# Optimization experiments

Hardware: AMD Instinct MI355X
Metric: run time of the kernel (lower is better)

The kernel has to match this reference:

```python
"""Hybrid decoder layer: conditioned macaron SwiGLU FFNs around a parallel-branch token mixer.

One layer (DEPTH layers in general), all mixers causal:
  h = x + 0.5 * gate1(c) * SwiGLU_1(adaLN_1(RMSNorm(x), c))
  u = adaLN_2(RMSNorm(h), c)
  [q_sb,k_sb,v_sb | q_dn,k_dn,v_dn,z_dn,b_dn,a_dn | r_sb,r_dn] = u @ W_in   (one combined projection)
  y_sb = Up_sb(StickBreakingAttention(QKNorm(q_sb), QKNorm(k_sb), v_sb))   (8 heads x 64)
  y_dn = Up_dn(GatedDeltaNet(conv+silu(q,k,v), beta, decay, out-gate z))     (4 heads x 128)
  h = h + gate2(c) * W_out(sigmoid(r_sb) * y_sb + sigmoid(r_dn) * y_dn)
  out = h + 0.5 * gate3(c) * SwiGLU_2(adaLN_3(RMSNorm(h), c))
Inputs: x (BATCH, SEQ, D_MODEL), c (BATCH, D_MODEL), per-layer weights stacked on a leading DEPTH axis.
Output: (BATCH, SEQ, D_MODEL).
"""
import jax, jax.numpy as jnp
from jax import lax
import numpy as np

D_MODEL = 1024
BATCH = 8
SEQ = 2048
DEPTH = 1

SB_HEADS = 8
SB_HEAD_DIM = 64
SB_BLOCK = 128
DN_HEADS = 4
DN_KEY_DIM = 128
DN_VALUE_DIM = 128
DN_CONV = 4
DN_CHUNK = 64
D_FF = 2816
N_MOD = 9
EPS = 1e-6

SB_W = SB_HEADS * SB_HEAD_DIM
DN_QK_W = DN_HEADS * DN_KEY_DIM
DN_V_W = DN_HEADS * DN_VALUE_DIM
IN_SPLITS = (SB_W, SB_W, SB_W, DN_QK_W, DN_QK_W, DN_V_W, DN_V_W, DN_HEADS, DN_HEADS, D_MODEL, D_MODEL)
IN_WIDTH = 3 * SB_W + 2 * DN_QK_W + 2 * DN_V_W + 2 * DN_HEADS + 2 * D_MODEL


def rms_norm(x, gain):
    xf = x.astype(jnp.float32)
    y = xf * lax.rsqrt(jnp.mean(xf * xf, axis=-1, keepdims=True) + EPS)
    return (y * gain.astype(jnp.float32)).astype(x.dtype)


def l2_norm(x):
    xf = x.astype(jnp.float32)
    return xf * lax.rsqrt(jnp.sum(xf * xf, axis=-1, keepdims=True) + EPS)


def modulate(x, shift, scale):
    return x * (1.0 + scale) + shift


def swiglu(u, w_in, w_out):
    a, b = jnp.split(u @ w_in, 2, axis=-1)
    return (jax.nn.silu(a) * b) @ w_out


def causal_depthwise_conv(x, w):
    k = w.shape[0]
    return lax.conv_general_dilated(
        x, w[:, None, :].astype(x.dtype), window_strides=(1,), padding=[(k - 1, 0)],
        dimension_numbers=("NWC", "WIO", "NWC"), feature_group_count=x.shape[-1])


def stick_breaking_attention(q, k, v):
    seq = q.shape[2]
    scale = SB_HEAD_DIM ** -0.5
    outs = []
    for blk in range(seq // SB_BLOCK):
        start = blk * SB_BLOCK
        end = start + SB_BLOCK
        qb = q[:, :, start:end]
        kb = k[:, :, :end]
        vb = v[:, :, :end]
        z = jnp.einsum("bhqd,bhkd->bhqk", qb, kb, preferred_element_type=jnp.float32) * scale
        t_pos = start + jnp.arange(SB_BLOCK)[:, None]
        s_pos = jnp.arange(end)[None, :]
        causal = s_pos < t_pos
        log_beta = jax.nn.log_sigmoid(z)
        log_keep = jnp.where(causal, jax.nn.log_sigmoid(-z), 0.0)
        later = lax.cumsum(log_keep, axis=3, reverse=True) - log_keep
        w = jnp.where(causal, jnp.exp(log_beta + later), 0.0)
        outs.append(jnp.einsum("bhqk,bhkd->bhqd", w.astype(v.dtype), vb))
    return jnp.concatenate(outs, axis=2)


def gated_delta_rule_chunked(q, k, v, g, beta):
    bsz, seq, nh, dk = q.shape
    dv = v.shape[-1]
    c = DN_CHUNK
    n = seq // c
    f32 = jnp.float32
    q = q.astype(f32) * (dk ** -0.5)
    chunk = lambda a: a.astype(f32).transpose(0, 2, 1, 3).reshape(bsz, nh, n, c, a.shape[-1])
    q, k, v = chunk(q), chunk(k), chunk(v)
    g = jnp.cumsum(g.astype(f32).transpose(0, 2, 1).reshape(bsz, nh, n, c), axis=-1)
    beta = beta.astype(f32).transpose(0, 2, 1).reshape(bsz, nh, n, c)
    kb = k * beta[..., None]
    vb = v * beta[..., None]
    incl = jnp.tril(jnp.ones((c, c), dtype=bool))
    strict = jnp.tril(jnp.ones((c, c), dtype=bool), -1)
    diff = g[..., :, None] - g[..., None, :]
    decay = jnp.where(incl, jnp.exp(jnp.where(incl, diff, 0.0)), 0.0)
    lower = jnp.where(strict, jnp.einsum("bhnid,bhnjd->bhnij", kb, k) * decay, 0.0)
    rhs = jnp.concatenate([vb, kb * jnp.exp(g)[..., None]], axis=-1)
    sol = lax.linalg.triangular_solve(lower, rhs, left_side=True, lower=True, unit_diagonal=True)
    u, w = sol[..., :dv], sol[..., dv:]
    a_qk = jnp.where(incl, jnp.einsum("bhnid,bhnjd->bhnij", q, k) * decay, 0.0)

    def step(state, inp):
        q_c, k_c, u_c, w_c, g_c, a_c = inp
        v_new = u_c - jnp.matmul(w_c, state)
        o = jnp.matmul(q_c * jnp.exp(g_c)[..., None], state) + jnp.matmul(a_c, v_new)
        g_last = g_c[..., -1]
        k_dec = k_c * jnp.exp(g_last[..., None] - g_c)[..., None]
        state = state * jnp.exp(g_last)[..., None, None] + jnp.einsum("bhcd,bhce->bhde", k_dec, v_new)
        return state, o

    xs = tuple(jnp.moveaxis(a, 2, 0) for a in (q, k, u, w, g, a_qk))
    state0 = jnp.zeros((bsz, nh, dk, dv), f32)
    _, o = lax.scan(step, state0, xs)
    o = jnp.moveaxis(o, 0, 2).reshape(bsz, nh, seq, dv)
    return o.transpose(0, 2, 1, 3)


def hybrid_mixer(u, w_in, g_q_sb, g_k_sb, w_conv, a_log, dt_bias, g_dn_out, w_up_sb, w_up_dn, w_out):
    bsz, seq, _ = u.shape
    offsets = [int(o) for o in np.cumsum(IN_SPLITS)[:-1]]
    (q_sb, k_sb, v_sb, q_dn, k_dn, v_dn, z_dn, b_dn, a_dn, r_sb, r_dn) = jnp.split(u @ w_in, offsets, axis=-1)

    to_heads = lambda t: t.reshape(bsz, seq, SB_HEADS, SB_HEAD_DIM)
    q_a = rms_norm(to_heads(q_sb), g_q_sb).transpose(0, 2, 1, 3)
    k_a = rms_norm(to_heads(k_sb), g_k_sb).transpose(0, 2, 1, 3)
    v_a = to_heads(v_sb).transpose(0, 2, 1, 3)
    y_sb = stick_breaking_attention(q_a, k_a, v_a)
    y_sb = y_sb.transpose(0, 2, 1, 3).reshape(bsz, seq, SB_W) @ w_up_sb

    qkv = jax.nn.silu(causal_depthwise_conv(jnp.concatenate([q_dn, k_dn, v_dn], axis=-1), w_conv))
    q_b, k_b, v_b = jnp.split(qkv, [DN_QK_W, 2 * DN_QK_W], axis=-1)
    q_b = l2_norm(q_b.reshape(bsz, seq, DN_HEADS, DN_KEY_DIM))
    k_b = l2_norm(k_b.reshape(bsz, seq, DN_HEADS, DN_KEY_DIM))
    v_b = v_b.reshape(bsz, seq, DN_HEADS, DN_VALUE_DIM)
    beta = jax.nn.sigmoid(b_dn.astype(jnp.float32))
    g = -jnp.exp(a_log.astype(jnp.float32)) * jax.nn.softplus(a_dn.astype(jnp.float32) + dt_bias.astype(jnp.float32))
    o = gated_delta_rule_chunked(q_b, k_b, v_b, g, beta)
    o = rms_norm(o, g_dn_out) * jax.nn.silu(z_dn.reshape(bsz, seq, DN_HEADS, DN_VALUE_DIM).astype(jnp.float32))
    y_dn = o.reshape(bsz, seq, DN_V_W).astype(u.dtype) @ w_up_dn

    merged = jax.nn.sigmoid(r_sb) * y_sb + jax.nn.sigmoid(r_dn) * y_dn
    return merged @ w_out


def setup_inputs(seed: int = 0) -> dict:
    key = jax.random.key(seed)
    ks = jax.random.split(key, 24)
    nrm = lambda k, shape, fan_in: jax.random.normal(k, shape, jnp.float32) * (fan_in ** -0.5)
    gain = lambda k, shape: 1.0 + 0.02 * jax.random.normal(k, shape, jnp.float32)
    dt = jnp.exp(jax.random.uniform(ks[14], (DEPTH, DN_HEADS), jnp.float32, np.log(1e-3), np.log(1e-1)))
    return {
        "x": jax.random.normal(ks[0], (BATCH, SEQ, D_MODEL), jnp.float32),
        "c": jax.random.normal(ks[1], (BATCH, D_MODEL), jnp.float32),
        "w_ada": nrm(ks[2], (DEPTH, D_MODEL, N_MOD * D_MODEL), D_MODEL),
        "b_ada": 0.02 * jax.random.normal(ks[3], (DEPTH, N_MOD * D_MODEL), jnp.float32),
        "g_ffn1": gain(ks[4], (DEPTH, D_MODEL)),
        "w_ffn1_in": nrm(ks[5], (DEPTH, D_MODEL, 2 * D_FF), D_MODEL),
        "w_ffn1_out": nrm(ks[6], (DEPTH, D_FF, D_MODEL), D_FF),
        "g_mix": gain(ks[7], (DEPTH, D_MODEL)),
        "w_in": nrm(ks[8], (DEPTH, D_MODEL, IN_WIDTH), D_MODEL),
        "g_q_sb": gain(ks[9], (DEPTH, SB_HEAD_DIM)),
        "g_k_sb": gain(ks[10], (DEPTH, SB_HEAD_DIM)),
        "w_conv": nrm(ks[11], (DEPTH, DN_CONV, 2 * DN_QK_W + DN_V_W), DN_CONV),
        "a_log": jnp.log(jax.random.uniform(ks[12], (DEPTH, DN_HEADS), jnp.float32, 1.0, 16.0)),
        "dt_bias": dt + jnp.log(-jnp.expm1(-dt)),
        "g_dn_out": gain(ks[13], (DEPTH, DN_VALUE_DIM)),
        "w_up_sb": nrm(ks[15], (DEPTH, SB_W, D_MODEL), SB_W),
        "w_up_dn": nrm(ks[16], (DEPTH, DN_V_W, D_MODEL), DN_V_W),
        "w_out": nrm(ks[17], (DEPTH, D_MODEL, D_MODEL), D_MODEL),
        "g_ffn2": gain(ks[18], (DEPTH, D_MODEL)),
        "w_ffn2_in": nrm(ks[19], (DEPTH, D_MODEL, 2 * D_FF), D_MODEL),
        "w_ffn2_out": nrm(ks[20], (DEPTH, D_FF, D_MODEL), D_FF),
    }


def reference(x, c, w_ada, b_ada, g_ffn1, w_ffn1_in, w_ffn1_out, g_mix, w_in, g_q_sb, g_k_sb, w_conv,
              a_log, dt_bias, g_dn_out, w_up_sb, w_up_dn, w_out, g_ffn2, w_ffn2_in, w_ffn2_out):
    h = x
    cond = jax.nn.silu(c)
    for l in range(DEPTH):
        mod = cond @ w_ada[l] + b_ada[l]
        sh1, sc1, gt1, sh2, sc2, gt2, sh3, sc3, gt3 = [m[:, None, :] for m in jnp.split(mod, N_MOD, axis=-1)]
        u = modulate(rms_norm(h, g_ffn1[l]), sh1, sc1)
        h = h + 0.5 * gt1 * swiglu(u, w_ffn1_in[l], w_ffn1_out[l])
        u = modulate(rms_norm(h, g_mix[l]), sh2, sc2)
        h = h + gt2 * hybrid_mixer(u, w_in[l], g_q_sb[l], g_k_sb[l], w_conv[l], a_log[l], dt_bias[l],
                                   g_dn_out[l], w_up_sb[l], w_up_dn[l], w_out[l])
        u = modulate(rms_norm(h, g_ffn2[l]), sh3, sc3)
        h = h + 0.5 * gt3 * swiglu(u, w_ffn2_in[l], w_ffn2_out[l])
    return h.astype(x.dtype)
```

## Files before the change

kernel.hip:

```cpp
#include <hip/hip_runtime.h>
#include <hip/hip_cooperative_groups.h>
#include <cstdio>
namespace cg = cooperative_groups;

#define LAS __attribute__((address_space(3)))
typedef unsigned short bf16_t;
typedef short bf16x8 __attribute__((ext_vector_type(8)));
typedef float f32x4 __attribute__((ext_vector_type(4)));
typedef unsigned u32x4 __attribute__((ext_vector_type(4)));
typedef unsigned u32x2 __attribute__((ext_vector_type(2)));
typedef float f32x16 __attribute__((ext_vector_type(16)));
typedef float f32x2 __attribute__((ext_vector_type(2)));
typedef __bf16 nbf16x2 __attribute__((ext_vector_type(2)));

constexpr int T = 16384, D = 1024, SEQ = 2048, NB = 8, FF = 2816, NIN = 5632, INW = 5640, NMOD = 9216;
constexpr int C_QSB = 0, C_KSB = 512, C_VSB = 1024, C_QDN = 1536, C_KDN = 2048, C_VDN = 2560, C_ZDN = 3072, C_RSB = 3584, C_RDN = 4608;
constexpr float EPS = 1e-6f;
constexpr int LDS_BYTES = 163840, BST_OFF = LDS_BYTES - 64;
constexpr size_t MiB = 1024 * 1024;
constexpr size_t WS_MOD = 0, WS_BG = 512 * 1024, WS_SS = 242 * MiB, WS_W = 2 * MiB;
constexpr size_t W_FFIN = WS_W, W_FFOUT = W_FFIN + (size_t)2 * FF * D * 2, W_IN = W_FFOUT + (size_t)D * FF * 2, W_UPSB = W_IN + (size_t)NIN * D * 2,
                 W_UPDN = W_UPSB + (size_t)D * 512 * 2, W_OUT = W_UPDN + (size_t)D * 512 * 2, W_END = W_OUT + (size_t)D * D * 2;
constexpr size_t WS_U = 34 * MiB, WS_P = 66 * MiB;
static_assert(W_END <= WS_U, "weights overflow");
constexpr size_t WS_EGL = 384 * 1024, WS_CTR = 400 * 1024, WS_BAR = 416 * 1024;
constexpr size_t WS_VT = W_FFIN;
static_assert((size_t)T * 512 * 2 <= W_IN - W_FFIN, "Vt overflow");

enum { I_X = 0, I_C, I_WADA, I_BADA, I_GFFN1, I_WFFN1IN, I_WFFN1OUT, I_GMIX, I_WIN, I_GQSB, I_GKSB, I_WCONV, I_ALOG, I_DTBIAS, I_GDNOUT, I_WUPSB, I_WUPDN, I_WOUT, I_GFFN2, I_WFFN2IN, I_WFFN2OUT, N_IN };
struct Params { const float* in[N_IN]; float* out; unsigned char* ws; };

__device__ __forceinline__ float bf_lo(unsigned w) { return __uint_as_float(w << 16); }
__device__ __forceinline__ float bf_hi(unsigned w) { return __uint_as_float(w & 0xffff0000u); }
__device__ __forceinline__ float bf2f(bf16_t b) { return __uint_as_float(((unsigned)b) << 16); }
__device__ __forceinline__ unsigned pk2(float lo, float hi) { unsigned r; asm("v_cvt_pk_bf16_f32 %0, %1, %2" : "=v"(r) : "v"(lo), "v"(hi)); return r; }
__device__ __forceinline__ unsigned cpk2(float lo, float hi) { const f32x2 v = {lo, hi}; return __builtin_bit_cast(unsigned, __builtin_convertvector(v, nbf16x2)); }
__device__ __forceinline__ bf16_t f2bf(float f) { return (bf16_t)(pk2(f, 0.f) & 0xffffu); }
__device__ __forceinline__ float fexp(float x) { return __builtin_amdgcn_exp2f(x * 1.4426950408889634f); }
__device__ __forceinline__ float flog(float x) { return __builtin_amdgcn_logf(x) * 0.6931471805599453f; }
__device__ __forceinline__ float fsigmoid(float x) { return __builtin_amdgcn_rcpf(1.f + fexp(-x)); }
__device__ __forceinline__ float fsilu(float x) { return x * fsigmoid(x); }
__device__ __forceinline__ float fsoftplus(float x) { return fmaxf(x, 0.f) + flog(1.f + fexp(-fabsf(x))); }
__device__ __forceinline__ float wave_sum(float v) {
#pragma unroll
    for (int o = 1; o < 64; o <<= 1) v += __shfl_xor(v, o);
    return v;
}
#define LDS_WAIT() asm volatile("s_waitcnt lgkmcnt(0)" ::: "memory")

namespace pg8 {
constexpr int BM = 256, BK = 64, HALF = 128, HTB = HALF * BK * 2, STAGE_BYTES = 8 * HTB, NXCD = 8, WGM = 8;
__host__ __device__ __forceinline__ int lds_byte(int r, int c) { const int st = (r >> 4) * 2 + (c >> 5), rr = r & 15, cc = c & 31, ob = rr * 64 + cc * 2; return st * 1024 + (ob ^ (((ob >> 9) & 1) << 5)); }
__host__ __device__ __forceinline__ void stage_rc(int b, int& R, int& C) { const int st = b / 1024, sb = b % 1024, swz = sb ^ (((sb >> 9) & 1) << 5); R = (st >> 1) * 16 + swz / 64; C = (st & 1) * 32 + (swz % 64) / 2; }
__host__ __device__ __forceinline__ int perm32(int rho) { const int n = rho >> 4, i = rho & 15; return 8 * (i >> 2) + 4 * n + (i & 3); }
struct Unit { int pm, pn; };
struct Gemm { const bf16_t* A; const bf16_t* Bt; int M, N, K, lda; int jt; int jbytes; };
struct StaticOrder {
    int nM, nN, nwg, G, c;
    __host__ __device__ void init(int M, int N, int G_, int c_) { nM = M / BM; nN = N / BM; nwg = nM * nN; G = G_; c = c_; }
    __host__ __device__ bool next(int i, Unit& u) const {
        const long L = (long)i * G + c; if (L >= nwg) return false;
        int wgid = (int)L; { const int q = nwg / NXCD, r = nwg % NXCD, xcd = wgid % NXCD, off = wgid / NXCD; wgid = (xcd < r ? xcd * (q + 1) : r * (q + 1) + (xcd - r) * q) + off; }
        const int nig = WGM * nN, gid = wgid / nig, fm = gid * WGM, gsz = (nM - fm) < WGM ? (nM - fm) : WGM;
        u.pm = fm + ((wgid % nig) % gsz); u.pn = (wgid % nig) / gsz; return true;
    }
};
template <class Epi>
__device__ __forceinline__ void gemm_phase(LAS unsigned char* lds, const Gemm g, const StaticOrder& S, const Epi& E) {
    int tid = threadIdx.x; asm volatile("" : "+v"(tid));
    const int wid = __builtin_amdgcn_readfirstlane(tid >> 6), lane = tid & 63, wr = wid >> 2, wc = wid & 3, fr = lane & 15, fq = lane >> 4;
    const int K = g.K, nt = K / BK, lda = g.lda;
    unsigned voffA[2], voffB[2];
#pragma unroll
    for (int i = 0; i < 2; ++i) { int R, C; stage_rc(tid * 16 + i * 8192, R, C); const int Rb = Epi::PERM ? ((R & ~31) + perm32(R & 31)) : R;
        voffA[i] = (unsigned)(R * lda + C) * 2u; voffB[i] = (unsigned)(Rb * K + C) * 2u; }
    const size_t kstep = (size_t)(BK * 2);
    const size_t hstepA = (size_t)HALF * lda * 2, hstepB = (size_t)HALF * K * 2;
    const size_t tstepA = 2 * hstepA, tstepB = 2 * hstepB;
    const unsigned ldsw = (unsigned)wid * 1024u;
    const int aoff = lds_byte(wr * 64 + fr, fq * 8), boff = lds_byte(wc * 32 + fr, fq * 8);
#define PG8_SA(b, h) (((b) * 2 + (h)) * HTB)
#define PG8_SB(b, h) ((4 + (b) * 2 + (h)) * HTB)
#define PG8_STAGE(bufoff, gbase, voff) do { _Pragma("unroll") for (int _i = 0; _i < 2; ++_i) \
        __builtin_amdgcn_global_load_lds((const unsigned*)((const char*)(gbase) + (voff)[_i]), (LAS unsigned*)(lds + (bufoff) + ldsw + _i * 8192), 16, 0, 0); } while (0)
#define PG8_LDA(dst, b, h) do { _Pragma("unroll") for (int m = 0; m < 4; ++m) _Pragma("unroll") for (int k = 0; k < 2; ++k) dst[m][k] = *(const LAS bf16x8*)(lds + PG8_SA(b, h) + aoff + m * 2048 + k * 1024); } while (0)
#define PG8_LDB(dst, b, h) do { _Pragma("unroll") for (int n = 0; n < 2; ++n) _Pragma("unroll") for (int k = 0; k < 2; ++k) dst[n][k] = *(const LAS bf16x8*)(lds + PG8_SB(b, h) + boff + n * 2048 + k * 1024); } while (0)
#define PG8_MMA(ai, bj, At, Bt) do { __builtin_amdgcn_s_setprio(1); _Pragma("unroll") for (int m = 0; m < 4; ++m) _Pragma("unroll") for (int n = 0; n < 2; ++n) _Pragma("unroll") for (int k = 0; k < 2; ++k) \
        acc[ai][bj][m][n] = __builtin_amdgcn_mfma_f32_16x16x32_bf16(Bt[n][k], At[m][k], acc[ai][bj][m][n], 0, 0, 0); __builtin_amdgcn_s_setprio(0); } while (0)
#define PG8_WAIT_V(n) asm volatile("s_waitcnt vmcnt(" #n ")" ::: "memory")
#define PG8_WAIT_L(n) asm volatile("s_waitcnt lgkmcnt(" #n ")" ::: "memory")
#define PG8_BAR __builtin_amdgcn_s_barrier()
// ... 22 lines not shown
        for (int t = 0; t < nt; t += 2) {
            const bool last = (t == nt - 2);
            const char* a1 = cA + (size_t)(t + 1) * kstep + (t + 1 >= g.jt ? g.jbytes : 0);
            const char* a2 = last ? nA : cA + (size_t)(t + 2) * kstep + (t + 2 >= g.jt ? g.jbytes : 0); const char* b2 = last ? nB : cB + (size_t)(t + 2) * kstep;
            const char* a3 = a2 + kstep; const char* b3 = b2 + kstep;
            if constexpr (Epi::HAS_MID) { if (t == g.jt) E.mid(acc, cur, wr, wc, fr, fq); }
            PG8_LDB(B0, 0, 0); PG8_SCHED; PG8_LDA(At, 0, 0); PG8_STAGE(PG8_SA(1, 1), a1 + hstepA, voffA);
            PG8_WAIT_L(8); PG8_BAR; PG8_WAIT_L(0); PG8_MMA(0, 0, At, B0); PG8_BAR; PG8_SCHED;
            PG8_LDB(B1, 0, 1); PG8_STAGE(PG8_SB(0, 0), b2, voffB);
            PG8_BAR; PG8_WAIT_L(0); PG8_MMA(0, 1, At, B1); PG8_BAR;
            PG8_LDA(At, 0, 1); PG8_STAGE(PG8_SA(0, 0), a2, voffA);
            PG8_BAR; PG8_WAIT_L(0); PG8_MMA(1, 0, At, B0); PG8_BAR; PG8_SCHED;
            PG8_STAGE(PG8_SB(0, 1), b2 + hstepB, voffB);
            PG8_WAIT_V(6); PG8_BAR; PG8_MMA(1, 1, At, B1); PG8_BAR;
            PG8_LDB(B0, 1, 0); PG8_SCHED; PG8_LDA(At, 1, 0); PG8_STAGE(PG8_SA(0, 1), a2 + hstepA, voffA);
            PG8_WAIT_L(8); PG8_BAR; PG8_WAIT_L(0); PG8_MMA(0, 0, At, B0); PG8_BAR; PG8_SCHED;
            PG8_LDB(B1, 1, 1); PG8_STAGE(PG8_SB(1, 0), b3, voffB);
            PG8_BAR; PG8_WAIT_L(0); PG8_MMA(0, 1, At, B1); PG8_BAR;
            PG8_LDA(At, 1, 1); PG8_STAGE(PG8_SA(1, 0), a3, voffA);
            PG8_BAR; PG8_WAIT_L(0); PG8_MMA(1, 0, At, B0); PG8_BAR; PG8_SCHED;
            PG8_STAGE(PG8_SB(1, 1), b3 + hstepB, voffB);
            PG8_WAIT_V(6); PG8_BAR; PG8_MMA(1, 1, At, B1); PG8_BAR;
        }
        E(acc, cur, wr, wc, fr, fq);
        if (!has_next) break;
#pragma unroll
        for (int a = 0; a < 2; ++a)
#pragma unroll
            for (int b = 0; b < 2; ++b)
#pragma unroll
                for (int m = 0; m < 4; ++m)
#pragma unroll
                    for (int n = 0; n < 2; ++n) acc[a][b][m][n] = (f32x4){0.f, 0.f, 0.f, 0.f};
        cur = nxt; cA = nA; cB = nB; ++ui;
    }
    PG8_WAIT_V(0);
    if (wr == 0) PG8_BAR;
    PG8_BAR;
#undef PG8_SA
#undef PG8_SB
#undef PG8_STAGE
#undef PG8_LDA
#undef PG8_LDB
#undef PG8_MMA
#undef PG8_WAIT_V
#undef PG8_WAIT_L
#undef PG8_BAR
#undef PG8_SCHED
}
}

typedef const f32x4 (&AccRef)[2][2][4][2];
struct EpiBf16 {
    static constexpr bool PERM = true, HAS_MID = false;
    bf16_t* O; int ldc;
    __device__ __forceinline__ void operator()(AccRef acc, const pg8::Unit& u, int wr, int wc, int fr, int fq) const {
        const int row0 = u.pm * 256 + wr * 64 + fr, col0 = u.pn * 256 + wc * 32 + 8 * fq;
#pragma unroll
        for (int ai = 0; ai < 2; ++ai)
#pragma unroll
            for (int m = 0; m < 4; ++m) { bf16_t* rowp = O + (size_t)(row0 + ai * 128 + m * 16) * ldc + col0;
#pragma unroll
                for (int bj = 0; bj < 2; ++bj) { const f32x4 v0 = acc[ai][bj][m][0], v1 = acc[ai][bj][m][1];
                    u32x4 w; w.x = pk2(v0[0], v0[1]); w.y = pk2(v0[2], v0[3]); w.z = pk2(v1[0], v1[1]); w.w = pk2(v1[2], v1[3]);
                    *(u32x4*)(rowp + bj * 128) = w; } }
    }
};
struct EpiSwiGLU {
    static constexpr bool PERM = true, HAS_MID = false;
    bf16_t* O; int ldc;
    __device__ __forceinline__ void operator()(AccRef acc, const pg8::Unit& u, int wr, int wc, int fr, int fq) const {
        const int row0 = u.pm * 256 + wr * 64 + fr, col0 = u.pn * 128 + wc * 32 + 8 * fq;
#pragma unroll
        for (int ai = 0; ai < 2; ++ai)
#pragma unroll
            for (int m = 0; m < 4; ++m) { bf16_t* rowp = O + (size_t)(row0 + ai * 128 + m * 16) * ldc + col0;
                float r[8];
#pragma unroll
                for (int n = 0; n < 2; ++n)
#pragma unroll
                    for (int j = 0; j < 4; ++j) { const float a = acc[ai][0][m][n][j], b = acc[ai][1][m][n][j]; r[n * 4 + j] = fsilu(a) * b; }
                u32x4 w; w.x = pk2(r[0], r[1]); w.y = pk2(r[2], r[3]); w.z = pk2(r[4], r[5]); w.w = pk2(r[6], r[7]);
                *(u32x4*)rowp = w; }
    }
};
struct EpiResid {
    static constexpr bool PERM = false, HAS_MID = false;
    const float* base; float* out; const float* gate; float scale;
    __device__ __forceinline__ void operator()(AccRef acc, const pg8::Unit& u, int wr, int wc, int fr, int fq) const {
        const int row0 = u.pm * 256 + wr * 64 + fr, col0 = u.pn * 256 + wc * 32 + 4 * fq;
        const float* gp = gate + (size_t)(u.pm >> 3) * NMOD + col0;
        f32x4 gv[2][2];
#pragma unroll
        for (int bj = 0; bj < 2; ++bj)
#pragma unroll
            for (int n = 0; n < 2; ++n) gv[bj][n] = *(const f32x4*)(gp + bj * 128 + n * 16) * scale;
#pragma unroll
        for (int ai = 0; ai < 2; ++ai) {
            f32x4 bs[4][2][2];
#pragma unroll
            for (int m = 0; m < 4; ++m) { const size_t off = (size_t)(row0 + ai * 128 + m * 16) * D + col0;
#pragma unroll
                for (int bj = 0; bj < 2; ++bj)
#pragma unroll
                    for (int n = 0; n < 2; ++n) bs[m][bj][n] = *(const f32x4*)(base + off + bj * 128 + n * 16); }
#pragma unroll
            for (int m = 0; m < 4; ++m) { const size_t off = (size_t)(row0 + ai * 128 + m * 16) * D + col0;
#pragma unroll
                for (int bj = 0; bj < 2; ++bj)
#pragma unroll
                    for (int n = 0; n < 2; ++n) *(f32x4*)(out + off + bj * 128 + n * 16) = bs[m][bj][n] + gv[bj][n] * acc[ai][bj][m][n]; }
            asm volatile("" ::: "memory"); }
    }
};
struct EpiGateFused {
    static constexpr bool PERM = true, HAS_MID = true;
    const bf16_t* Rsb; const bf16_t* Rdn; bf16_t* O;
    __device__ __forceinline__ void mid(f32x4 (&acc)[2][2][4][2], const pg8::Unit& u, int wr, int wc, int fr, int fq) const {
        int row0 = u.pm * 256 + wr * 64 + fr, col0 = u.pn * 256 + wc * 32 + 8 * fq;
        asm volatile("" : "+v"(row0), "+v"(col0));
#pragma unroll
        for (int ai = 0; ai < 2; ++ai)
#pragma unroll
            for (int mp = 0; mp < 2; ++mp) {
                u32x4 av[2][2], dv[2][2];
#pragma unroll
                for (int mm = 0; mm < 2; ++mm)
#pragma unroll
                    for (int bj = 0; bj < 2; ++bj) { const size_t row = (size_t)(row0 + ai * 128 + (2 * mp + mm) * 16);
                        av[mm][bj] = *(const u32x4*)(Rsb + row * NIN + col0 + bj * 128); dv[mm][bj] = *(const u32x4*)(Rdn + row * NIN + col0 + bj * 128); }
#pragma unroll
                for (int mm = 0; mm < 2; ++mm)
#pragma unroll
                    for (int bj = 0; bj < 2; ++bj) { const int m = 2 * mp + mm; const u32x4 a = av[mm][bj], d = dv[mm][bj];
                        const float ra[8] = {bf_lo(a.x), bf_hi(a.x), bf_lo(a.y), bf_hi(a.y), bf_lo(a.z), bf_hi(a.z), bf_lo(a.w), bf_hi(a.w)};
                        const float rd[8] = {bf_lo(d.x), bf_hi(d.x), bf_lo(d.y), bf_hi(d.y), bf_lo(d.z), bf_hi(d.z), bf_lo(d.w), bf_hi(d.w)};
#pragma unroll
                        for (int e = 0; e < 8; ++e) { const float q = (1.0f + fexp(fminf(-rd[e], 30.0f))) * __builtin_amdgcn_rcpf(1.0f + fexp(-ra[e])); acc[ai][bj][m][e >> 2][e & 3] *= q; } }
                asm volatile("" ::: "memory"); }
    }
    __device__ __forceinline__ void operator()(AccRef acc, const pg8::Unit& u, int wr, int wc, int fr, int fq) const {
        const int row0 = u.pm * 256 + wr * 64 + fr, col0 = u.pn * 256 + wc * 32 + 8 * fq;
#pragma unroll
        for (int ai = 0; ai < 2; ++ai) {
            u32x4 dv[4][2];
#pragma unroll
            for (int m = 0; m < 4; ++m)
#pragma unroll
                for (int bj = 0; bj < 2; ++bj) dv[m][bj] = *(const u32x4*)(Rdn + (size_t)(row0 + ai * 128 + m * 16) * NIN + col0 + bj * 128);
#pragma unroll
            for (int m = 0; m < 4; ++m) { const size_t row = (size_t)(row0 + ai * 128 + m * 16);
#pragma unroll
                for (int bj = 0; bj < 2; ++bj) { const u32x4 d = dv[m][bj];
                    const f32x4 v0 = acc[ai][bj][m][0], v1 = acc[ai][bj][m][1];
#define SGC(x) __builtin_amdgcn_rcpf(1.0f + fexp(fminf(-(x), 30.0f)))
                    const float r[8] = {SGC(bf_lo(d.x)) * v0[0], SGC(bf_hi(d.x)) * v0[1], SGC(bf_lo(d.y)) * v0[2], SGC(bf_hi(d.y)) * v0[3],
                                        SGC(bf_lo(d.z)) * v1[0], SGC(bf_hi(d.z)) * v1[1], SGC(bf_lo(d.w)) * v1[2], SGC(bf_hi(d.w)) * v1[3]};
#undef SGC
                    u32x4 w; w.x = pk2(r[0], r[1]); w.y = pk2(r[2], r[3]); w.z = pk2(r[4], r[5]); w.w = pk2(r[6], r[7]);
                    *(u32x4*)(O + row * D + col0 + bj * 128) = w; } } }
    }
};
template <class Epi> __device__ __forceinline__ void run_gemm(LAS unsigned char* lds, const bf16_t* A, int lda, const bf16_t* Bt, int N, int K, const Epi& E, int jt = 1 << 30, int jbytes = 0) {
    pg8::Gemm g{A, Bt, T, N, K, lda, jt, jbytes}; pg8::StaticOrder S; S.init(T, N, (int)gridDim.x, (int)blockIdx.x);
    pg8::gemm_phase<Epi>(lds, g, S, E);
}

__device__ __forceinline__ void transpose_item(const float* W, int ldw, int s0, int k0, bf16_t* WT, int ldk, int d0, LAS float* scr, int lane) {
    float tv[32];
#pragma unroll
    for (int i = 0; i < 32; ++i) tv[i] = W[(size_t)(k0 + 2 * i + (lane >> 5)) * ldw + s0 + (lane & 31)];
#pragma unroll
    for (int i = 0; i < 32; ++i) scr[(2 * i + (lane >> 5)) * 33 + (lane & 31)] = tv[i];
    LDS_WAIT();
    const int c = lane & 7;
#pragma unroll
    for (int j = 0; j < 4; ++j) { const int n = (lane >> 3) + 8 * j; const LAS float* s = scr + (8 * c) * 33 + n;
        u32x4 o; o.x = pk2(s[0 * 33], s[1 * 33]); o.y = pk2(s[2 * 33], s[3 * 33]); o.z = pk2(s[4 * 33], s[5 * 33]); o.w = pk2(s[6 * 33], s[7 * 33]);
        *(u32x4*)(WT + (size_t)(d0 + n) * ldk + k0 + 8 * c) = o; }
    LDS_WAIT();
}
struct TrD { const float* W; int ldw, s0, k0; bf16_t* WT; int ldk, d0; };
__device__ __forceinline__ TrD ffn_item_desc(const float* w_in, const float* w_out, bf16_t* wt_in, bf16_t* wt_out, int it) {
    if (it < 2816) { const int kb = it / 176, nb = it % 176, d0 = nb * 32, pn = d0 >> 8, bj = (d0 >> 7) & 1, c = d0 & 127, s0 = bj * FF + pn * 128 + c; return TrD{w_in, 2 * FF, s0, kb * 64, wt_in, D, d0}; }
    const int r = it - 2816, kb = r / 32, nb = r % 32; return TrD{w_out, D, nb * 32, kb * 64, wt_out, FF, nb * 32};
}
__device__ __forceinline__ void ffn_weight_items(const float* w_in, const float* w_out, bf16_t* wt_in, bf16_t* wt_out, LAS float* scr, int gw, int ngw, int lane) {
    constexpr int NIT = 2816 + 1408;
    float tv[32];
#define TR_LOAD(d_) do { _Pragma("unroll") for (int i = 0; i < 32; ++i) tv[i] = (d_).W[(size_t)((d_).k0 + 2 * i + (lane >> 5)) * (d_).ldw + (d_).s0 + (lane & 31)]; } while (0)
    if (gw < NIT) { const TrD d0_ = ffn_item_desc(w_in, w_out, wt_in, wt_out, gw); TR_LOAD(d0_); }
    for (int it = gw; it < NIT; it += ngw) {
        const TrD d = ffn_item_desc(w_in, w_out, wt_in, wt_out, it);
#pragma unroll
        for (int i = 0; i < 32; ++i) scr[(2 * i + (lane >> 5)) * 33 + (lane & 31)] = tv[i];
        LDS_WAIT();
        if (it + ngw < NIT) { const TrD dn = ffn_item_desc(w_in, w_out, wt_in, wt_out, it + ngw); TR_LOAD(dn); }
        const int c = lane & 7;
#pragma unroll
        for (int j = 0; j < 4; ++j) { const int n = (lane >> 3) + 8 * j; const LAS float* s_ = scr + (8 * c) * 33 + n;
            u32x4 o; o.x = pk2(s_[0 * 33], s_[1 * 33]); o.y = pk2(s_[2 * 33], s_[3 * 33]); o.z = pk2(s_[4 * 33], s_[5 * 33]); o.w = pk2(s_[6 * 33], s_[7 * 33]);
            *(u32x4*)(d.WT + (size_t)(d.d0 + n) * d.ldk + d.k0 + 8 * c) = o; }
        LDS_WAIT();
    }
#undef TR_LOAD
}
__device__ __forceinline__ void mixer_weight_items(const Params& p, LAS float* scr, int gw, int ngw, int lane) {
    unsigned char* ws = p.ws;
    for (int it = gw; it < 2816 + 256 + 256 + 512; it += ngw) {
        int r = it;
        if (r < 2816) { const int kb = r / 176, nb = r % 176, d0 = nb * 32, s0 = d0 < C_RSB ? d0 : d0 + 8; transpose_item(p.in[I_WIN], INW, s0, kb * 64, (bf16_t*)(ws + W_IN), D, d0, scr, lane); continue; } r -= 2816;
// ... 64 lines not shown
#pragma unroll
        for (int j = 0; j < 4; ++j) { const f32x4 sh = shv[j], sc = scv[j];
            const f32x4 uu = v[j] * rstd * g4[j] * (sc + 1.0f) + sh;
            u32x2 w; w.x = pk2(uu[0], uu[1]); w.y = pk2(uu[2], uu[3]); o8[64 * j] = w;
            if (DN) {
#pragma unroll
                for (int e = 0; e < 4; ++e) { const int k = 4 * lane + 256 * j + e; const LAS f32x4* wp = (const LAS f32x4*)(wl + 8 * k + 4 * (k >> 2)); const f32x4 w0 = wp[0], w1 = wp[1];
                    dot[0] += uu[e] * w0[0]; dot[1] += uu[e] * w0[1]; dot[2] += uu[e] * w0[2]; dot[3] += uu[e] * w0[3];
                    dot[4] += uu[e] * w1[0]; dot[5] += uu[e] * w1[1]; dot[6] += uu[e] * w1[2]; dot[7] += uu[e] * w1[3]; } } }
        if (DN) {
#pragma unroll
            for (int e = 0; e < 8; ++e) dot[e] = wave_sum(dot[e]);
            float mine = dot[0];
#pragma unroll
            for (int e = 1; e < 8; ++e) mine = (lane == e) ? dot[e] : mine;
            if (lane < 8) { float r;
                if (lane < 4) r = 1.0f / (1.0f + expf(-mine));
                else { const int hh = lane - 4; const float a = mine + p.in[I_DTBIAS][hh]; const float sp = a > 20.f ? a : log1pf(expf(a)); r = -expf(p.in[I_ALOG][hh]) * sp; }
                ((float*)(p.ws + WS_BG))[(size_t)row * 8 + lane] = r; } }
    }
    if (DN) __syncthreads();
}

__device__ __forceinline__ void unpack16(const bf16_t* p, float* f) {
    const u32x4 a = ((const u32x4*)p)[0], b = ((const u32x4*)p)[1];
    f[0] = bf_lo(a.x); f[1] = bf_hi(a.x); f[2] = bf_lo(a.y); f[3] = bf_hi(a.y); f[4] = bf_lo(a.z); f[5] = bf_hi(a.z); f[6] = bf_lo(a.w); f[7] = bf_hi(a.w);
    f[8] = bf_lo(b.x); f[9] = bf_hi(b.x); f[10] = bf_lo(b.y); f[11] = bf_hi(b.y); f[12] = bf_lo(b.z); f[13] = bf_hi(b.z); f[14] = bf_lo(b.w); f[15] = bf_hi(b.w);
}
__device__ __forceinline__ void pack16(bf16_t* p, const float* f) {
    u32x4 a, b; a.x = pk2(f[0], f[1]); a.y = pk2(f[2], f[3]); a.z = pk2(f[4], f[5]); a.w = pk2(f[6], f[7]); b.x = pk2(f[8], f[9]); b.y = pk2(f[10], f[11]); b.z = pk2(f[12], f[13]); b.w = pk2(f[14], f[15]);
    ((u32x4*)p)[0] = a; ((u32x4*)p)[1] = b;
}
__device__ __forceinline__ void prep_phase(const Params& p, int wave, int lane) {
    asm volatile("" : "+v"(lane));
    bf16_t* P = (bf16_t*)(p.ws + WS_P); bf16_t* U = (bf16_t*)(p.ws + WS_U);
    const int ch = 16 * lane;
    float gsb[16], wcv[4][16];
    { const float* gp = (ch < 512 ? p.in[I_GQSB] : p.in[I_GKSB]) + (ch & 63); const float sc = ch < 512 ? 0.18033688011112042f : 1.0f;
#pragma unroll
        for (int e = 0; e < 16; ++e) gsb[e] = gp[e] * sc;
#pragma unroll
        for (int i = 0; i < 4; ++i)
#pragma unroll
            for (int e = 0; e < 16; ++e) wcv[i][e] = p.in[I_WCONV][i * 1536 + ch + e]; }
    for (int row = blockIdx.x * 8 + wave; row < T; row += gridDim.x * 8) {
        const int tl = row & (SEQ - 1);
// ... 499 lines not shown
    const float* mod = (const float*)(ws + WS_MOD);
    LAS float* scr = (LAS float*)(lds + wave * 16384);

    unsigned* barw = (unsigned*)(ws + WS_BAR);
    volatile LAS unsigned* bst = (volatile LAS unsigned*)(lds + BST_OFF);
    if (tid < 2) bst[tid] = 0u;
    __syncthreads();
    if (p.ws == nullptr) grid.sync();
    const XcdBarrier xbar = xcd_barrier_post(barw, bst);
    REP(1) { if (PH(0)) for (int it = blockIdx.x; it < NMOD / 64; it += G) mod_item(p, lds, it, tid, wave, lane);
    { const int nmod = NMOD / 64;
      if (PH(0)) { if (G >= nmod + 64) { if ((int)blockIdx.x >= nmod) ffn_weight_items(p.in[I_WFFN1IN], p.in[I_WFFN1OUT], (bf16_t*)(ws + W_FFIN), (bf16_t*)(ws + W_FFOUT), scr, wave * (G - nmod) + ((int)blockIdx.x - nmod), (G - nmod) * 8, lane); }
                   else ffn_weight_items(p.in[I_WFFN1IN], p.in[I_WFFN1OUT], (bf16_t*)(ws + W_FFIN), (bf16_t*)(ws + W_FFOUT), scr, gw, ngw, lane); } }
    __syncthreads(); }
    xcd_barrier(xbar);
    if (PROBE == 3) for (int i = 0; i < 16; ++i) xcd_barrier(xbar);
    REP(1) if (PH(1)) norm_mod_phase<false>(p, lds, p.in[I_X], p.in[I_GFFN1], 0, U, tid, wave, lane);
    xcd_barrier(xbar);
    REP(2) if (PH(2)) run_gemm(lds, U, D, (const bf16_t*)(ws + W_FFIN), 2 * FF, D, EpiSwiGLU{P, FF});
    { const int nfull = (64 * 22) % G, nidle = nfull ? G - nfull : G;
      const int ib = nfull ? (int)blockIdx.x - nfull : (int)blockIdx.x;
      if (PH(0) && ib >= 0) mixer_weight_items(p, scr, wave * nidle + ib, nidle * 8, lane); }
    xcd_barrier(xbar);
    REP(2) if (PH(3)) run_gemm(lds, P, FF, (const bf16_t*)(ws + W_FFOUT), D, FF, EpiResid{p.in[I_X], p.out, mod + 2 * D, 0.5f});
    xcd_barrier(xbar);
    REP(1) if (PH(4)) norm_mod_phase<true>(p, lds, p.out, p.in[I_GMIX], 3, U, tid, wave, lane);
    xcd_barrier(xbar);
    REP(2) if (PH(5)) run_gemm(lds, U, D, (const bf16_t*)(ws + W_IN), NIN, D, EpiBf16{P, NIN});
    xcd_barrier(xbar);
    if (PH(6)) prep_phase(p, wave, lane);
    xcd_barrier(xbar);
    if (PH(7)) gdn_chunk_prep_phase(p, lds, tid, wave, lane);
    xcd_barrier(xbar);
    if (PH(15)) for (int it = blockIdx.x; it < 32; it += G) gdn_scan_block(p, lds, it, tid, wave, lane);
    if (PH(8)) {
        const unsigned x0 = xb_xcc_id() & 7u;
        for (unsigned dx = 0; dx < 8u; ++dx) { const unsigned x = (x0 + dx) & 7u; unsigned* ctr = (unsigned*)(ws + WS_CTR) + 64 * x;
            for (;;) { unsigned idx = 0; if (lane == 0) idx = atomicAdd(ctr, 1u); idx = __builtin_amdgcn_readfirstlane(idx);
                if (idx >= 512u) break;
                attn_item_mfma(P, (const bf16_t*)(ws + WS_VT), (int)(8u * x + (idx & 7u)), 63 - (int)(idx >> 3), lane); } } }
    xcd_barrier(xbar);
    if (PH(9)) gdn_finalize_phase(p, wave, lane);
    xcd_barrier(xbar);
    if (PH(10)) run_gemm(lds, P + C_QSB, NIN, (const bf16_t*)(ws + W_UPSB), D, 1024, EpiGateFused{P + C_RSB, P + C_RDN, U}, 8, (C_VDN - C_QSB) * 2 - 8 * 128);
    xcd_barrier(xbar);
    if (PH(11)) run_gemm(lds, U, D, (const bf16_t*)(ws + W_OUT), D, D, EpiResid{p.out, p.out, mod + 5 * D, 1.0f});
    xcd_barrier(xbar);
    REP(1) if (PH(12)) norm_mod_phase<false>(p, lds, p.out, p.in[I_GFFN2], 6, U, tid, wave, lane);
    __syncthreads();
    if (PH(12)) ffn_weight_items(p.in[I_WFFN2IN], p.in[I_WFFN2OUT], (bf16_t*)(ws + W_FFIN), (bf16_t*)(ws + W_FFOUT), scr, gw, ngw, lane);
    xcd_barrier(xbar);
    REP(2) if (PH(13)) run_gemm(lds, U, D, (const bf16_t*)(ws + W_FFIN), 2 * FF, D, EpiSwiGLU{P, FF});
    xcd_barrier(xbar);
    if (PH(14)) run_gemm(lds, P, FF, (const bf16_t*)(ws + W_FFOUT), D, FF, EpiResid{p.out, p.out, mod + 8 * D, 0.5f});
}

extern "C" void kernel_launch(void* const* d_in, const int* in_sizes, int n_in, void* d_out, int out_size, void* d_ws, size_t ws_size, hipStream_t stream) {
    static int grid_blocks = 0;
    if (!grid_blocks) {
        int dev = 0, cus = 0, per_cu = 0;
        (void)hipGetDevice(&dev);
        (void)hipDeviceGetAttribute(&cus, hipDeviceAttributeMultiprocessorCount, dev);
        (void)hipFuncSetAttribute((const void*)fwd_megakernel, hipFuncAttributeMaxDynamicSharedMemorySize, LDS_BYTES);
        (void)hipOccupancyMaxActiveBlocksPerMultiprocessor(&per_cu, (const void*)fwd_megakernel, 512, LDS_BYTES);
        if (per_cu < 1) { fprintf(stderr, "occupancy query says %d blocks/CU\n", per_cu); per_cu = 1; }
        grid_blocks = cus;
    }
    Params p{};
    for (int i = 0; i < N_IN; ++i) p.in[i] = (const float*)d_in[i];
    p.out = (float*)d_out; p.ws = (unsigned char*)d_ws;
    (void)hipMemsetAsync((char*)d_ws + WS_CTR, 0, (WS_BAR - WS_CTR) + XCD_BAR_WORDS * 4, stream);
    void* args[] = {&p};
    hipError_t e = hipLaunchCooperativeKernel((const void*)fwd_megakernel, dim3(grid_blocks), dim3(512), args, LDS_BYTES, stream);
    if (e != hipSuccess) fprintf(stderr, "cooperative launch failed: %s (grid %d)\n", hipGetErrorString(e), grid_blocks);
}
```

Before: 1.166 ms.

## Fuse RMSNorm+adaLN into residual GEMM epilogues via cross-block row-sum exchange

When the grid has 256 blocks, the residual GEMM epilogues (after FFN1-out and W_out) also compute per-row sum-of-squares partials. They exchange these across the four N-tiles through global slots and atomic counters, then write the normalized, modulated bf16 activations directly. This removes the separate norm_mod passes and one grid barrier each. The DeltaNet beta/decay gate computation moves to a dedicated phase, and half of the FFN2 weight conversion is moved into idle blocks during the mixer input GEMM, with a new workspace buffer. The fused path relies on every row tile's four N-tile blocks being co-resident and spin-waiting, which could stall or serialize.

Result: no change. 1.163 ms (-0.3%).

```diff
diff --git a/kernel.hip b/kernel.hip
--- a/kernel.hip
+++ b/kernel.hip
@@ -21,9 +21,10 @@
 constexpr size_t WS_MOD = 0, WS_BG = 512 * 1024, WS_SS = 242 * MiB, WS_W = 2 * MiB;
 constexpr size_t W_FFIN = WS_W, W_FFOUT = W_FFIN + (size_t)2 * FF * D * 2, W_IN = W_FFOUT + (size_t)D * FF * 2, W_UPSB = W_IN + (size_t)NIN * D * 2,
                  W_UPDN = W_UPSB + (size_t)D * 512 * 2, W_OUT = W_UPDN + (size_t)D * 512 * 2, W_END = W_OUT + (size_t)D * D * 2;
-constexpr size_t WS_U = 34 * MiB, WS_P = 66 * MiB;
+constexpr size_t WS_U = 34 * MiB, WS_P = 66 * MiB, WS_F2IN = 242 * MiB;
 static_assert(W_END <= WS_U, "weights overflow");
-constexpr size_t WS_EGL = 384 * 1024, WS_CTR = 400 * 1024, WS_BAR = 416 * 1024;
+constexpr size_t WS_EGL = 384 * 1024, WS_CTR = 400 * 1024, WS_BAR = 416 * 1024, WS_XCNT = 432 * 1024, WS_ZEND = 464 * 1024;
+constexpr size_t WS_XSLOT = 1 * MiB;
 constexpr size_t WS_VT = W_FFIN;
 static_assert((size_t)T * 512 * 2 <= W_IN - W_FFIN, "Vt overflow");
 
@@ -66,7 +67,7 @@
     }
 };
 template <class Epi>
-__device__ __forceinline__ void gemm_phase(LAS unsigned char* lds, const Gemm g, const StaticOrder& S, const Epi& E) {
+__device__ __forceinline__ void gemm_phase(LAS unsigned char* lds, const Gemm g, const StaticOrder& S, const Epi E) {
     int tid = threadIdx.x; asm volatile("" : "+v"(tid));
     const int wid = __builtin_amdgcn_readfirstlane(tid >> 6), lane = tid & 63, wr = wid >> 2, wc = wid & 3, fr = lane & 15, fq = lane >> 4;
     const int K = g.K, nt = K / BK, lda = g.lda;
@@ -135,7 +136,7 @@
             PG8_STAGE(PG8_SB(1, 1), b3 + hstepB, voffB);
             PG8_WAIT_V(6); PG8_BAR; PG8_MMA(1, 1, At, B1); PG8_BAR;
         }
-        E(acc, cur, wr, wc, fr, fq);
+        if constexpr (!Epi::AFTER) E(acc, cur, wr, wc, fr, fq);
         if (!has_next) break;
 #pragma unroll
         for (int a = 0; a < 2; ++a)
@@ -150,6 +151,7 @@
     PG8_WAIT_V(0);
     if (wr == 0) PG8_BAR;
     PG8_BAR;
+    if constexpr (Epi::AFTER) E.fused(acc, cur, wr, wc, fr, fq, lds, wid, lane);
 #undef PG8_SA
 #undef PG8_SB
 #undef PG8_STAGE
@@ -165,7 +167,7 @@
 
 typedef const f32x4 (&AccRef)[2][2][4][2];
 struct EpiBf16 {
-    static constexpr bool PERM = true, HAS_MID = false;
+    static constexpr bool PERM = true, HAS_MID = false, AFTER = false;
     bf16_t* O; int ldc;
     __device__ __forceinline__ void operator()(AccRef acc, const pg8::Unit& u, int wr, int wc, int fr, int fq) const {
         const int row0 = u.pm * 256 + wr * 64 + fr, col0 = u.pn * 256 + wc * 32 + 8 * fq;
@@ -180,7 +182,7 @@
     }
 };
 struct EpiSwiGLU {
-    static constexpr bool PERM = true, HAS_MID = false;
+    static constexpr bool PERM = true, HAS_MID = false, AFTER = false;
     bf16_t* O; int ldc;
     __device__ __forceinline__ void operator()(AccRef acc, const pg8::Unit& u, int wr, int wc, int fr, int fq) const {
         const int row0 = u.pm * 256 + wr * 64 + fr, col0 = u.pn * 128 + wc * 32 + 8 * fq;
@@ -198,7 +200,7 @@
     }
 };
 struct EpiResid {
-    static constexpr bool PERM = false, HAS_MID = false;
+    static constexpr bool PERM = false, HAS_MID = false, AFTER = false;
     const float* base; float* out; const float* gate; float scale;
     __device__ __forceinline__ void operator()(AccRef acc, const pg8::Unit& u, int wr, int wc, int fr, int fq) const {
         const int row0 = u.pm * 256 + wr * 64 + fr, col0 = u.pn * 256 + wc * 32 + 4 * fq;
@@ -226,8 +228,73 @@
             asm volatile("" ::: "memory"); }
     }
 };
+struct EpiResidNorm {
+    static constexpr bool PERM = false, HAS_MID = false, AFTER = true;
+    const float* base; float* out; const float* gate;
+    const float* gain; const float* modsh; bf16_t* un;
+    unsigned* xslot; unsigned* cnt; float scale; int pad_;
+    __device__ __forceinline__ void fused(f32x4 (&acc)[2][2][4][2], const pg8::Unit& u, int wr, int wc, int fr, int fq, LAS unsigned char* lds, int wid, int lane) const {
+        const int row0 = u.pm * 256 + wr * 64 + fr, col0 = u.pn * 256 + wc * 32 + 4 * fq, tid = wid * 64 + lane;
+        LAS float* Pt = (LAS float*)lds; LAS float* St = (LAS float*)(lds + 4096);
+        const float* gp = gate + (size_t)(u.pm >> 3) * NMOD + col0;
+        f32x4 gv[2][2];
+#pragma unroll
+        for (int bj = 0; bj < 2; ++bj)
+#pragma unroll
+            for (int n = 0; n < 2; ++n) gv[bj][n] = *(const f32x4*)(gp + bj * 128 + n * 16) * scale;
+#pragma unroll
+        for (int ai = 0; ai < 2; ++ai) {
+            f32x4 bs[4][2][2];
+#pragma unroll
+            for (int m = 0; m < 4; ++m) { const size_t off = (size_t)(row0 + ai * 128 + m * 16) * D + col0;
+#pragma unroll
+                for (int bj = 0; bj < 2; ++bj)
+#pragma unroll
+                    for (int n = 0; n < 2; ++n) bs[m][bj][n] = *(const f32x4*)(base + off + bj * 128 + n * 16); }
+#pragma unroll
+            for (int m = 0; m < 4; ++m) { const size_t off = (size_t)(row0 + ai * 128 + m * 16) * D + col0; float sq = 0.f;
+#pragma unroll
+                for (int bj = 0; bj < 2; ++bj)
+#pragma unroll
+                    for (int n = 0; n < 2; ++n) { const f32x4 hv = bs[m][bj][n] + gv[bj][n] * acc[ai][bj][m][n]; acc[ai][bj][m][n] = hv; *(f32x4*)(out + off + bj * 128 + n * 16) = hv;
+                        sq += (hv[0] * hv[0] + hv[1] * hv[1]) + (hv[2] * hv[2] + hv[3] * hv[3]); }
+                sq += __shfl_xor(sq, 16); sq += __shfl_xor(sq, 32);
+                if (fq == 0) Pt[(ai * 128 + wr * 64 + m * 16 + fr) * 4 + wc] = sq; }
+            asm volatile("" ::: "memory"); }
+        LDS_WAIT(); __syncthreads();
+        if (tid < 256) { const f32x4 t4 = *(const LAS f32x4*)(Pt + tid * 4); const float sq = (t4[0] + t4[1]) + (t4[2] + t4[3]);
+            __hip_atomic_store(xslot + ((size_t)(u.pm * 256 + tid) * 4 + u.pn), __float_as_uint(sq), __ATOMIC_RELAXED, __HIP_MEMORY_SCOPE_AGENT);
+            asm volatile("s_waitcnt vmcnt(0)" ::: "memory");
+            if (lane == 0) __hip_atomic_fetch_add(cnt + 64 * u.pm, 1u, __ATOMIC_RELAXED, __HIP_MEMORY_SCOPE_AGENT); }
+        if (wid == 0) { unsigned spins = 0;
+            while ((unsigned)__builtin_amdgcn_readfirstlane(__hip_atomic_load(cnt + 64 * u.pm, __ATOMIC_RELAXED, __HIP_MEMORY_SCOPE_AGENT)) < 16u) { __builtin_amdgcn_s_sleep(2); if (++spins > (1u << 22)) break; }
+            __builtin_amdgcn_fence(__ATOMIC_ACQUIRE, "agent"); asm volatile("s_waitcnt vmcnt(0)" ::: "memory"); }
+        __syncthreads();
+        if (tid < 256) { const unsigned* sl = xslot + (size_t)(u.pm * 256 + tid) * 4; float sq = 0.f;
+#pragma unroll
+            for (int t = 0; t < 4; ++t) sq += __uint_as_float(__hip_atomic_load(sl + t, __ATOMIC_RELAXED, __HIP_MEMORY_SCOPE_AGENT));
+            St[tid] = 1.0f / sqrtf(sq * (1.f / D) + EPS); }
+        LDS_WAIT(); __syncthreads();
+        const float* shp = modsh + (size_t)(u.pm >> 3) * NMOD + col0;
+        f32x4 gs[2][2], sh[2][2];
+#pragma unroll
+        for (int bj = 0; bj < 2; ++bj)
+#pragma unroll
+            for (int n = 0; n < 2; ++n) { gs[bj][n] = *(const f32x4*)(gain + col0 + bj * 128 + n * 16) * (*(const f32x4*)(shp + D + bj * 128 + n * 16) + 1.0f); sh[bj][n] = *(const f32x4*)(shp + bj * 128 + n * 16); }
+#pragma unroll
+        for (int ai = 0; ai < 2; ++ai)
+#pragma unroll
+            for (int m = 0; m < 4; ++m) { const int r = ai * 128 + wr * 64 + m * 16 + fr; const float rstd = St[r]; bf16_t* up = un + (size_t)(u.pm * 256 + r) * D + col0;
+#pragma unroll
+                for (int bj = 0; bj < 2; ++bj)
+#pragma unroll
+                    for (int n = 0; n < 2; ++n) { const f32x4 uu = acc[ai][bj][m][n] * rstd * gs[bj][n] + sh[bj][n];
+                        *(u32x2*)(up + bj * 128 + n * 16) = (u32x2){pk2(uu[0], uu[1]), pk2(uu[2], uu[3])}; } }
+        __syncthreads();
+    }
+};
 struct EpiGateFused {
-    static constexpr bool PERM = true, HAS_MID = true;
+    static constexpr bool PERM = true, HAS_MID = true, AFTER = false;
     const bf16_t* Rsb; const bf16_t* Rdn; bf16_t* O;
     __device__ __forceinline__ void mid(f32x4 (&acc)[2][2][4][2], const pg8::Unit& u, int wr, int wc, int fr, int fq) const {
         int row0 = u.pm * 256 + wr * 64 + fr, col0 = u.pn * 256 + wc * 32 + 8 * fq;
@@ -274,7 +341,7 @@
                     *(u32x4*)(O + row * D + col0 + bj * 128) = w; } } }
     }
 };
-template <class Epi> __device__ __forceinline__ void run_gemm(LAS unsigned char* lds, const bf16_t* A, int lda, const bf16_t* Bt, int N, int K, const Epi& E, int jt = 1 << 30, int jbytes = 0) {
+template <class Epi> __device__ __forceinline__ void run_gemm(LAS unsigned char* lds, const bf16_t* A, int lda, const bf16_t* Bt, int N, int K, const Epi E, int jt = 1 << 30, int jbytes = 0) {
     pg8::Gemm g{A, Bt, T, N, K, lda, jt, jbytes}; pg8::StaticOrder S; S.init(T, N, (int)gridDim.x, (int)blockIdx.x);
     pg8::gemm_phase<Epi>(lds, g, S, E);
 }
@@ -298,8 +365,8 @@
     if (it < 2816) { const int kb = it / 176, nb = it % 176, d0 = nb * 32, pn = d0 >> 8, bj = (d0 >> 7) & 1, c = d0 & 127, s0 = bj * FF + pn * 128 + c; return TrD{w_in, 2 * FF, s0, kb * 64, wt_in, D, d0}; }
     const int r = it - 2816, kb = r / 32, nb = r % 32; return TrD{w_out, D, nb * 32, kb * 64, wt_out, FF, nb * 32};
 }
-__device__ __forceinline__ void ffn_weight_items(const float* w_in, const float* w_out, bf16_t* wt_in, bf16_t* wt_out, LAS float* scr, int gw, int ngw, int lane) {
-    constexpr int NIT = 2816 + 1408;
+__device__ __forceinline__ void ffn_weight_items(const float* w_in, const float* w_out, bf16_t* wt_in, bf16_t* wt_out, LAS float* scr, int gw, int ngw, int lane, int lo = 0, int NIT = 2816 + 1408) {
+    gw += lo;
     float tv[32];
 #define TR_LOAD(d_) do { _Pragma("unroll") for (int i = 0; i < 32; ++i) tv[i] = (d_).W[(size_t)((d_).k0 + 2 * i + (lane >> 5)) * (d_).ldw + (d_).s0 + (lane & 31)]; } while (0)
     if (gw < NIT) { const TrD d0_ = ffn_item_desc(w_in, w_out, wt_in, wt_out, gw); TR_LOAD(d0_); }
@@ -410,6 +477,37 @@
     if (DN) __syncthreads();
 }
 
+__device__ __forceinline__ void dn_gate_phase(const Params& p, LAS unsigned char* lds, const bf16_t* u2, int tid, int wave, int lane) {
+    asm volatile("" : "+v"(tid), "+v"(lane));
+    LAS float* wl = (LAS float*)lds;
+    for (int i = tid; i < D * 8; i += 512) { const int k = i >> 3, j = i & 7; wl[8 * k + 4 * (k >> 2) + j] = p.in[I_WIN][(size_t)k * INW + C_RSB + j]; }
+    __syncthreads();
+    const int rstep = gridDim.x * 8;
+    u32x4 na, nb;
+    { const int r0 = blockIdx.x * 8 + wave; const bf16_t* up = u2 + (size_t)(r0 < T ? r0 : 0) * D + 16 * lane; na = ((const u32x4*)up)[0]; nb = ((const u32x4*)up)[1]; }
+    for (int row = blockIdx.x * 8 + wave; row < T; row += rstep) {
+        const u32x4 ca = na, cb = nb;
+        { const int rn = row + rstep < T ? row + rstep : row; const bf16_t* up = u2 + (size_t)rn * D + 16 * lane; na = ((const u32x4*)up)[0]; nb = ((const u32x4*)up)[1]; }
+        const unsigned w8[8] = {ca.x, ca.y, ca.z, ca.w, cb.x, cb.y, cb.z, cb.w};
+        float dot[8];
+#pragma unroll
+        for (int e = 0; e < 8; ++e) dot[e] = 0.f;
+#pragma unroll
+        for (int e = 0; e < 16; ++e) { const int k = 16 * lane + e; const LAS f32x4* wp = (const LAS f32x4*)(wl + 8 * k + 4 * (k >> 2)); const f32x4 w0 = wp[0], w1 = wp[1];
+            const float uv = (e & 1) ? bf_hi(w8[e >> 1]) : bf_lo(w8[e >> 1]);
+            dot[0] += uv * w0[0]; dot[1] += uv * w0[1]; dot[2] += uv * w0[2]; dot[3] += uv * w0[3]; dot[4] += uv * w1[0]; dot[5] += uv * w1[1]; dot[6] += uv * w1[2]; dot[7] += uv * w1[3]; }
+#pragma unroll
+        for (int e = 0; e < 8; ++e) dot[e] = wave_sum(dot[e]);
+        float mine = dot[0];
+#pragma unroll
+        for (int e = 1; e < 8; ++e) mine = (lane == e) ? dot[e] : mine;
+        if (lane < 8) { float r;
+            if (lane < 4) r = 1.0f / (1.0f + expf(-mine));
+            else { const int hh = lane - 4; const float a = mine + p.in[I_DTBIAS][hh]; const float sp = a > 20.f ? a : log1pf(expf(a)); r = -expf(p.in[I_ALOG][hh]) * sp; }
+            ((float*)(p.ws + WS_BG))[(size_t)row * 8 + lane] = r; }
+    }
+    __syncthreads();
+}
 __device__ __forceinline__ void unpack16(const bf16_t* p, float* f) {
     const u32x4 a = ((const u32x4*)p)[0], b = ((const u32x4*)p)[1];
     f[0] = bf_lo(a.x); f[1] = bf_hi(a.x); f[2] = bf_lo(a.y); f[3] = bf_hi(a.y); f[4] = bf_lo(a.z); f[5] = bf_hi(a.z); f[6] = bf_lo(a.w); f[7] = bf_hi(a.w);
@@ -955,11 +1053,17 @@
       const int ib = nfull ? (int)blockIdx.x - nfull : (int)blockIdx.x;
       if (PH(0) && ib >= 0) mixer_weight_items(p, scr, wave * nidle + ib, nidle * 8, lane); }
     xcd_barrier(xbar);
-    REP(2) if (PH(3)) run_gemm(lds, P, FF, (const bf16_t*)(ws + W_FFOUT), D, FF, EpiResid{p.in[I_X], p.out, mod + 2 * D, 0.5f});
-    xcd_barrier(xbar);
-    REP(1) if (PH(4)) norm_mod_phase<true>(p, lds, p.out, p.in[I_GMIX], 3, U, tid, wave, lane);
+    const bool fusedn = (G == 256);
+    unsigned* xslot = (unsigned*)(ws + WS_XSLOT); unsigned* xcnt = (unsigned*)(ws + WS_XCNT);
+    if (fusedn) { if (PH(3)) run_gemm(lds, P, FF, (const bf16_t*)(ws + W_FFOUT), D, FF, EpiResidNorm{p.in[I_X], p.out, mod + 2 * D, p.in[I_GMIX], mod + 3 * D, U, xslot, xcnt, 0.5f, 0}); }
+    else { REP(2) if (PH(3)) run_gemm(lds, P, FF, (const bf16_t*)(ws + W_FFOUT), D, FF, EpiResid{p.in[I_X], p.out, mod + 2 * D, 0.5f}); }
+    xcd_barrier(xbar);
+    if (fusedn) { if (PH(4)) dn_gate_phase(p, lds, U, tid, wave, lane); }
+    else { REP(1) if (PH(4)) norm_mod_phase<true>(p, lds, p.out, p.in[I_GMIX], 3, U, tid, wave, lane); }
     xcd_barrier(xbar);
     REP(2) if (PH(5)) run_gemm(lds, U, D, (const bf16_t*)(ws + W_IN), NIN, D, EpiBf16{P, NIN});
+    { const int nfull = (64 * 22) % G, nidle = nfull ? G - nfull : G; const int ib = nfull ? (int)blockIdx.x - nfull : (int)blockIdx.x;
+      if (PH(12) && ib >= 0) ffn_weight_items(p.in[I_WFFN2IN], p.in[I_WFFN2OUT], (bf16_t*)(ws + WS_F2IN), (bf16_t*)(ws + W_FFOUT), scr, wave * nidle + ib, nidle * 8, lane, 0, 2816); }
     xcd_barrier(xbar);
     if (PH(6)) prep_phase(p, wave, lane);
     xcd_barrier(xbar);
@@ -977,13 +1081,14 @@
     xcd_barrier(xbar);
     if (PH(10)) run_gemm(lds, P + C_QSB, NIN, (const bf16_t*)(ws + W_UPSB), D, 1024, EpiGateFused{P + C_RSB, P + C_RDN, U}, 8, (C_VDN - C_QSB) * 2 - 8 * 128);
     xcd_barrier(xbar);
-    if (PH(11)) run_gemm(lds, U, D, (const bf16_t*)(ws + W_OUT), D, D, EpiResid{p.out, p.out, mod + 5 * D, 1.0f});
-    xcd_barrier(xbar);
-    REP(1) if (PH(12)) norm_mod_phase<false>(p, lds, p.out, p.in[I_GFFN2], 6, U, tid, wave, lane);
-    __syncthreads();
-    if (PH(12)) ffn_weight_items(p.in[I_WFFN2IN], p.in[I_WFFN2OUT], (bf16_t*)(ws + W_FFIN), (bf16_t*)(ws + W_FFOUT), scr, gw, ngw, lane);
-    xcd_barrier(xbar);
-    REP(2) if (PH(13)) run_gemm(lds, U, D, (const bf16_t*)(ws + W_FFIN), 2 * FF, D, EpiSwiGLU{P, FF});
+    if (fusedn) { if (PH(11)) run_gemm(lds, U, D, (const bf16_t*)(ws + W_OUT), D, D, EpiResidNorm{p.out, p.out, mod + 5 * D, p.in[I_GFFN2], mod + 6 * D, U, xslot + 64 * 256 * 4, xcnt + 64 * 64, 1.0f, 0}); }
+    else { if (PH(11)) run_gemm(lds, U, D, (const bf16_t*)(ws + W_OUT), D, D, EpiResid{p.out, p.out, mod + 5 * D, 1.0f}); }
+    xcd_barrier(xbar);
+    if (!fusedn) { REP(1) if (PH(12)) norm_mod_phase<false>(p, lds, p.out, p.in[I_GFFN2], 6, U, tid, wave, lane); }
+    __syncthreads();
+    if (PH(12)) ffn_weight_items(p.in[I_WFFN2IN], p.in[I_WFFN2OUT], (bf16_t*)(ws + WS_F2IN), (bf16_t*)(ws + W_FFOUT), scr, gw, ngw, lane, 2816, 2816 + 1408);
+    xcd_barrier(xbar);
+    REP(2) if (PH(13)) run_gemm(lds, U, D, (const bf16_t*)(ws + WS_F2IN), 2 * FF, D, EpiSwiGLU{P, FF});
     xcd_barrier(xbar);
     if (PH(14)) run_gemm(lds, P, FF, (const bf16_t*)(ws + W_FFOUT), D, FF, EpiResid{p.out, p.out, mod + 8 * D, 0.5f});
 }
@@ -1002,7 +1107,8 @@
     Params p{};
     for (int i = 0; i < N_IN; ++i) p.in[i] = (const float*)d_in[i];
     p.out = (float*)d_out; p.ws = (unsigned char*)d_ws;
-    (void)hipMemsetAsync((char*)d_ws + WS_CTR, 0, (WS_BAR - WS_CTR) + XCD_BAR_WORDS * 4, stream);
+    static_assert(WS_BAR + XCD_BAR_WORDS * 4 <= WS_XCNT, "control words");
+    (void)hipMemsetAsync((char*)d_ws + WS_CTR, 0, WS_ZEND - WS_CTR, stream);
     void* args[] = {&p};
     hipError_t e = hipLaunchCooperativeKernel((const void*)fwd_megakernel, dim3(grid_blocks), dim3(512), args, LDS_BYTES, stream);
     if (e != hipSuccess) fprintf(stderr, "cooperative launch failed: %s (grid %d)\n", hipGetErrorString(e), grid_blocks);
```
